# Performance work log

Hardware: AMD Instinct MI355X
Metric: run time of the kernel (lower is better)

The kernel has to match this reference:

```python
"""Hybrid streaming encoder step, YOCO-style dual path.

Layers 0..N_A-1: RMSNorm -> multi-scale retention (RetNet, chunkwise-recurrent, per-token causal) -> residual,
                 RMSNorm -> SwiGLU -> residual.
After layer N_A-1 the residual stream is RMSNorm-ed once and projected to ONE shared K/V (grouped, 4 kv heads)
and per-head log-forget values log f = log_sigmoid(w_f.x + b_f).
Layers N_A..DEPTH-1: RMSNorm -> query proj -> forgetting attention (FoX) over the shared K/V with logit bias
                 F[t]-F[s] (F = cumsum log f), per-token causal, 128-query blocks -> residual; RMSNorm -> SwiGLU -> residual.
Final RMSNorm.

Inputs:
  x_prompt   (BATCH, SEQ, D_MODEL)        first SEQ frames of BATCH new streams (positions 0..SEQ-1)
  x_sample   (DEC_BATCH, DEC_SEQ, D_MODEL) next frames of running streams (positions PAST_LEN..)
  state_ret  (N_A, DEC_BATCH, RET_HEADS, RET_DK, RET_DV)   retention state per A layer
  cache_k    (DEC_BATCH, PAST_LEN, FOX_KV_HEADS, FOX_HD)   shared keys
  cache_v    (DEC_BATCH, PAST_LEN, FOX_KV_HEADS, FOX_HD)   shared values
  cache_logf (DEC_BATCH, PAST_LEN, FOX_HEADS)              shared per-row log-forget values
  then weights.
Output tuple:
  (y_prompt (BATCH,SEQ,D), y_sample (DEC_BATCH,DEC_SEQ,D),
   ret_state_prompt (N_A,BATCH,H,DK,DV), k_prompt (BATCH,SEQ,KVH,HD), v_prompt (BATCH,SEQ,KVH,HD),
   logf_prompt (BATCH,SEQ,FOX_HEADS),
   ret_state_sample (N_A,DEC_BATCH,H,DK,DV), k_sample (DEC_BATCH,DEC_SEQ,KVH,HD), v_sample (DEC_BATCH,DEC_SEQ,KVH,HD),
   logf_sample (DEC_BATCH,DEC_SEQ,FOX_HEADS))
"""
import jax, jax.numpy as jnp
from jax import lax

D_MODEL = 2048
BATCH = 4
SEQ = 8192
DEPTH = 2
DEC_BATCH = 8
DEC_SEQ = 32
PAST_LEN = 1024

CHUNK = 64
N_A = DEPTH // 2
N_B = DEPTH - N_A
RET_HEADS = 8
RET_DK = D_MODEL // RET_HEADS
RET_DV = 2 * D_MODEL // RET_HEADS
RET_QK = RET_HEADS * RET_DK
RET_V = RET_HEADS * RET_DV
ROPE_BASE = 10000.0
FOX_HEADS = 16
FOX_HD = D_MODEL // FOX_HEADS
FOX_KV_HEADS = 4
FOX_GROUP = FOX_HEADS // FOX_KV_HEADS
Q_BLOCK = 128
D_FF = -(-8 * D_MODEL // (3 * 256)) * 256
NORM_EPS = 1e-6
GN_EPS = 1e-5


F32 = jnp.float32


def _rmsnorm(x, g):
    x32 = x.astype(F32)
    y = x32 * lax.rsqrt(jnp.mean(x32 * x32, axis=-1, keepdims=True) + NORM_EPS)
    return (y * g.astype(F32)).astype(x.dtype)


def _swiglu(xn, wg, wu, wd):
    return (jax.nn.silu(xn @ wg) * (xn @ wu)) @ wd


def _rope(x, pos):
    half = x.shape[-1] // 2
    inv = ROPE_BASE ** (-jnp.arange(half, dtype=F32) / half)
    ang = pos.astype(F32)[:, None] * inv[None, :]
    cos = jnp.cos(ang)[None, :, None, :]
    sin = jnp.sin(ang)[None, :, None, :]
    x1, x2 = x[..., :half], x[..., half:]
    return jnp.concatenate([x1 * cos - x2 * sin, x1 * sin + x2 * cos], axis=-1)


def _log_gamma():
    return jnp.log(1.0 - jnp.exp2(-5.0 - jnp.arange(RET_HEADS, dtype=F32)))


def _ret_chunk(S, q, k, v, lg):
    c = q.shape[1]
    idx = jnp.arange(c, dtype=F32)
    diff = idx[:, None] - idx[None, :]
    dmask = jnp.where(diff >= 0, jnp.exp(lg[:, None, None] * jnp.maximum(diff, 0.0)), 0.0)
    scores = jnp.einsum('blhd,bmhd->bhlm', q, k) * dmask[None]
    inner = jnp.einsum('bhlm,bmhe->blhe', scores, v)
    cross = jnp.einsum('blhd,bhde->blhe', q, S) * jnp.exp(lg[None, :] * (idx[:, None] + 1.0))[None, :, :, None]
    kw = jnp.exp(lg[None, :] * (c - 1.0 - idx)[:, None])
    S_new = jnp.exp(lg * c)[None, :, None, None] * S + jnp.einsum('blhd,blhe->bhde', k * kw[None, :, :, None], v)
    return S_new, inner + cross


def _retention(xn, S0, pos, w_in, w_o):
    B, L, _ = xn.shape
    proj = xn @ w_in
    q, k, v, g = jnp.split(proj, [RET_QK, 2 * RET_QK, 2 * RET_QK + RET_V], axis=-1)
    q = _rope(q.reshape(B, L, RET_HEADS, RET_DK).astype(F32), pos)
    k = _rope(k.reshape(B, L, RET_HEADS, RET_DK).astype(F32), pos) * (RET_DK ** -0.5)
    v = v.reshape(B, L, RET_HEADS, RET_DV).astype(F32)
    c = min(CHUNK, L)
    n = L // c
    def to_chunks(t):
        return t.reshape(B, n, c, *t.shape[2:]).swapaxes(0, 1)
    lg = _log_gamma()
    S_fin, o = lax.scan(lambda S, xs: _ret_chunk(S, xs[0], xs[1], xs[2], lg), S0.astype(F32),
                        (to_chunks(q), to_chunks(k), to_chunks(v)))
    o = o.swapaxes(0, 1).reshape(B, L, RET_HEADS, RET_DV)
    mu = jnp.mean(o, axis=-1, keepdims=True)
    var = jnp.mean(jnp.square(o - mu), axis=-1, keepdims=True)
    o = (o - mu) * lax.rsqrt(var + GN_EPS)
    o = o.reshape(B, L, RET_V) * jax.nn.silu(g.astype(F32))
    return o.astype(xn.dtype) @ w_o, S_fin


def _shared_kv(h, norm_kv, w_k, w_v, w_f, b_f):
    B, L, _ = h.shape
    hn = _rmsnorm(h, norm_kv)
    k = (hn @ w_k).reshape(B, L, FOX_KV_HEADS, FOX_HD)
    v = (hn @ w_v).reshape(B, L, FOX_KV_HEADS, FOX_HD)
    logf = jax.nn.log_sigmoid((hn @ w_f).astype(F32) + b_f.astype(F32))
    return k, v, logf


def _fox_block(q, fq, qpos, k, v, fk, kpos):
    s = jnp.einsum('bqkgd,bskd->bkgqs', q, k).astype(F32) * (FOX_HD ** -0.5)
    s = s + jnp.transpose(fq, (0, 2, 3, 1))[..., None] - jnp.transpose(fk, (0, 2, 3, 1))[..., None, :]
    mask = kpos[None, :] <= qpos[:, None]
    p = jax.nn.softmax(jnp.where(mask, s, -jnp.inf), axis=-1)
    return jnp.einsum('bkgqs,bskd->bqkgd', p.astype(v.dtype), v)


def _fox(xn, k, v, F, q_start, w_q, w_o):
    B, Lq, _ = xn.shape
    Lk = k.shape[1]
    q = (xn @ w_q).reshape(B, Lq, FOX_KV_HEADS, FOX_GROUP, FOX_HD)
    Fk = F.reshape(B, Lk, FOX_KV_HEADS, FOX_GROUP)
    Fq = Fk[:, q_start:]
    kpos = jnp.arange(Lk)
    qpos = q_start + jnp.arange(Lq)
    qblk = min(Q_BLOCK, Lq)
    nb = Lq // qblk
    def blocks(t):
        return t.reshape(B, nb, qblk, *t.shape[2:]).swapaxes(0, 1)
    o = lax.map(lambda a: _fox_block(a[0], a[1], a[2], k, v, Fk, kpos),
                (blocks(q), blocks(Fq), qpos.reshape(nb, qblk)))
    o = o.swapaxes(0, 1).reshape(B, Lq, FOX_HEADS * FOX_HD)
    return o @ w_o


def setup_inputs(seed: int = 0) -> dict:
    key = jax.random.key(seed)
    ks = jax.random.split(key, 24)
    def w(k, shape, fan_in):
        return jax.random.normal(k, shape, F32) * (fan_in ** -0.5)
    def gain(k, shape):
        return 1.0 + 0.02 * jax.random.normal(k, shape, F32)
    return {
        'x_prompt': jax.random.normal(ks[0], (BATCH, SEQ, D_MODEL), F32),
        'x_sample': jax.random.normal(ks[1], (DEC_BATCH, DEC_SEQ, D_MODEL), F32),
        'state_ret': 0.5 * jax.random.normal(ks[2], (N_A, DEC_BATCH, RET_HEADS, RET_DK, RET_DV), F32),
        'cache_k': jax.random.normal(ks[3], (DEC_BATCH, PAST_LEN, FOX_KV_HEADS, FOX_HD), F32),
        'cache_v': jax.random.normal(ks[4], (DEC_BATCH, PAST_LEN, FOX_KV_HEADS, FOX_HD), F32),
        'cache_logf': jax.nn.log_sigmoid(4.0 + jax.random.normal(ks[5], (DEC_BATCH, PAST_LEN, FOX_HEADS), F32)),
        'norm_mix': gain(ks[6], (DEPTH, D_MODEL)),
        'norm_ffn': gain(ks[7], (DEPTH, D_MODEL)),
        'norm_kv': gain(ks[8], (D_MODEL,)),
        'norm_final': gain(ks[9], (D_MODEL,)),
        'w_ret_in': w(ks[10], (N_A, D_MODEL, 2 * RET_QK + 2 * RET_V), D_MODEL),
        'w_ret_o': w(ks[11], (N_A, RET_V, D_MODEL), RET_V),
        'w_kv_k': w(ks[12], (D_MODEL, FOX_KV_HEADS * FOX_HD), D_MODEL),
        'w_kv_v': w(ks[13], (D_MODEL, FOX_KV_HEADS * FOX_HD), D_MODEL),
        'w_kv_f': w(ks[14], (D_MODEL, FOX_HEADS), D_MODEL),
        'b_kv_f': jnp.linspace(1.0, 6.0, FOX_HEADS, dtype=F32) + 0.1 * jax.random.normal(ks[15], (FOX_HEADS,), F32),
        'w_fox_q': w(ks[16], (N_B, D_MODEL, FOX_HEADS * FOX_HD), D_MODEL),
        'w_fox_o': w(ks[17], (N_B, FOX_HEADS * FOX_HD, D_MODEL), FOX_HEADS * FOX_HD),
        'w_ffn_gate': w(ks[18], (DEPTH, D_MODEL, D_FF), D_MODEL),
        'w_ffn_up': w(ks[19], (DEPTH, D_MODEL, D_FF), D_MODEL),
        'w_ffn_down': w(ks[20], (DEPTH, D_FF, D_MODEL), D_FF),
    }


def reference(x_prompt, x_sample, state_ret, cache_k, cache_v, cache_logf, norm_mix, norm_ffn, norm_kv,
              norm_final, w_ret_in, w_ret_o, w_kv_k, w_kv_v, w_kv_f, b_kv_f, w_fox_q, w_fox_o,
              w_ffn_gate, w_ffn_up, w_ffn_down):
    Bp, Lp, _ = x_prompt.shape
    Ls = x_sample.shape[1]
    past = cache_k.shape[1]
    pos_p = jnp.arange(Lp)
    pos_s = past + jnp.arange(Ls)
    hp, hs = x_prompt, x_sample
    S_p_list, S_s_list = [], []
    for layer in range(DEPTH):
        if layer < N_A:
            S0p = jnp.zeros((Bp, RET_HEADS, RET_DK, RET_DV), F32)
            yp, Sp = _retention(_rmsnorm(hp, norm_mix[layer]), S0p, pos_p, w_ret_in[layer], w_ret_o[layer])
            ys, Ss = _retention(_rmsnorm(hs, norm_mix[layer]), state_ret[layer], pos_s, w_ret_in[layer], w_ret_o[layer])
            S_p_list.append(Sp)
            S_s_list.append(Ss)
        else:
            if layer == N_A:
                k_p, v_p, lf_p = _shared_kv(hp, norm_kv, w_kv_k, w_kv_v, w_kv_f, b_kv_f)
                k_s, v_s, lf_s = _shared_kv(hs, norm_kv, w_kv_k, w_kv_v, w_kv_f, b_kv_f)
                F_p = jnp.cumsum(lf_p, axis=1)
                k_all = jnp.concatenate([cache_k.astype(k_s.dtype), k_s], axis=1)
                v_all = jnp.concatenate([cache_v.astype(v_s.dtype), v_s], axis=1)
                F_s = jnp.cumsum(jnp.concatenate([cache_logf.astype(F32), lf_s], axis=1), axis=1)
            j = layer - N_A
            yp = _fox(_rmsnorm(hp, norm_mix[layer]), k_p, v_p, F_p, 0, w_fox_q[j], w_fox_o[j])
            ys = _fox(_rmsnorm(hs, norm_mix[layer]), k_all, v_all, F_s, past, w_fox_q[j], w_fox_o[j])
        hp = hp + yp
        hs = hs + ys
        hp = hp + _swiglu(_rmsnorm(hp, norm_ffn[layer]), w_ffn_gate[layer], w_ffn_up[layer], w_ffn_down[layer])
        hs = hs + _swiglu(_rmsnorm(hs, norm_ffn[layer]), w_ffn_gate[layer], w_ffn_up[layer], w_ffn_down[layer])
    y_prompt = _rmsnorm(hp, norm_final)
    y_sample = _rmsnorm(hs, norm_final)
    ret_state_prompt = jnp.stack(S_p_list, axis=0)
    ret_state_sample = jnp.stack(S_s_list, axis=0)
    return (y_prompt, y_sample, ret_state_prompt, k_p, v_p, lf_p, ret_state_sample, k_s, v_s, lf_s)
```

## Files before the change

### kernel.hip

```cpp
#include <hip/hip_runtime.h>
#include <hip/hip_cooperative_groups.h>
#include <cstdio>
#include <cstdint>
namespace cg = cooperative_groups;
__device__ __forceinline__ int opaque_tid() { int t = threadIdx.x; asm volatile("" : "+v"(t)); return t; }
namespace pg8 {
#define PG8_LAS __attribute__((address_space(3)))
typedef unsigned short bf16_t;
typedef short bf16x8 __attribute__((ext_vector_type(8)));
typedef float f32x4 __attribute__((ext_vector_type(4)));
typedef unsigned u32x4 __attribute__((ext_vector_type(4)));
constexpr int BM = 256, BK = 64, HALF = 128, HTB = HALF * BK * 2  , STAGE_BYTES = 8 * HTB, NXCD = 8, WGM = 4;

__host__ __device__ __forceinline__ int lds_byte(int r, int c) { const int st = (r >> 4) * 2 + (c >> 5), rr = r & 15, cc = c & 31, ob = rr * 64 + cc * 2; return st * 1024 + (ob ^ (((ob >> 9) & 1) << 5)); }
__host__ __device__ __forceinline__ void stage_rc(int b, int& R, int& C) { const int st = b / 1024, sb = b % 1024, swz = sb ^ (((sb >> 9) & 1) << 5); R = (st >> 1) * 16 + swz / 64; C = (st & 1) * 32 + (swz % 64) / 2; }
__host__ __device__ __forceinline__ int perm32(int rho) { const int n = rho >> 4, i = rho & 15; return 8 * (i >> 2) + 4 * n + (i & 3); }

struct Unit { int pm, pn; };
struct Gemm { const bf16_t* A; const bf16_t* Bt; int M, N, K, lda; };

struct StaticOrder {
    int nM, nN, nwg, G, c;
    __host__ __device__ void init(int M, int N, int G_, int c_) { nM = M / BM; nN = N / BM; nwg = nM * nN; G = G_; c = c_; }
    __host__ __device__ bool next(int i, Unit& u) const {
// ... 471 lines not shown
        HALF_STEP(pB0, pB1, mnB, alB, pA0, pA1, alA, t, 1, 0, 0);
        HALF_STEP(pA0, pA1, mnA, alA, pB0, pB1, alB, t + 1, 0, 1, 1);
    }
    const bool even = (NT & 1) == 0;
    if (even) { SBAR(); qkt<1, SK>(pB0, pB1, K_lds, r32, hi, S.qr, ACT(NT - 1)); SBAR(); }
#define QROW(e) (nxt.Q + (size_t)(wid * QBLK + r32) * D + ((e) >> 1) * 16 + hi * 8 + ((e) & 1) * 4)
    if constexpr (F32) { SLOAD_F((const float*)nxt.K, kbn); SBAR();
#pragma unroll
        for (int e = 0; e < 8; ++e) S.tq[e] = *(const f32x4*)QROW(e); }
    else { SLOAD_H(nxt.K, nxt.V, nxt.FB, kbn); SBAR();
#pragma unroll
        for (int d0 = 0; d0 < 8; ++d0) S.qr[d0] = load8<TIn>(nxt.Q + (size_t)(wid * QBLK + r32) * QS + d0 * 16 + hi * 8); }
    SBAR();
    finishSM(pA0, pA1, alA, l_reg, pa0, pa1, pa2, pa3); SBAR();
    if constexpr (F32) {
#pragma unroll
        for (int e = 8; e < 16; ++e) S.tq[e] = *(const f32x4*)QROW(e); SBAR(); }
#undef QROW
    pv_tile<0, SK>(o, vb0, pa0, pa1, pa2, pa3, ACT(even ? NT - 2 : NT - 1));
    if (even) { MASKT(pB0, pB1, NT - 1); partialSM(pB0, pB1, m_reg, mnB, alB); __syncthreads(); RESC(alB);
        finishSM(pB0, pB1, alB, l_reg, pa0, pa1, pa2, pa3); SBAR(); pv_tile<1, SK>(o, vb0, pa0, pa1, pa2, pa3, ACT(NT - 1)); }
    SBAR(); SEAM_K0();
    if (hi == 0) li_l[r32] = l_reg; asm volatile("s_waitcnt lgkmcnt(0)" ::: "memory");
    float rli[16];
#pragma unroll
    for (int r = 0; r < 16; ++r) rli[r] = __builtin_amdgcn_rcpf(li_l[crow(r, hi)]);
    TOut* Ow = cur.O + (size_t)(wid * QBLK) * OS;
#pragma unroll
    for (int r = 0; r < 16; ++r) { const int orow = crow(r, hi);
#pragma unroll
        for (int d0 = 0; d0 < 4; ++d0) { const float v = o[d0][r] * rli[r];
            if constexpr (same_t<TOut, float>::v) { Ow[(size_t)orow * OS + d0 * 32 + r32] = v; }
            else { const float vn = __shfl_xor(v, 1);
                   if ((r32 & 1) == 0) *(unsigned*)(Ow + (size_t)orow * OS + d0 * 32 + r32) = cvtpk(v, vn); } } }
    if constexpr (F32) {
#pragma unroll
        for (int d0 = 0; d0 < 8; ++d0) S.qr[d0] = pack8(S.tq[2 * d0], S.tq[2 * d0 + 1]); }
    __syncthreads();
#undef RESC
#undef KBASE
#undef ACT
#undef MASKT
#undef SEAM_K0
#undef HALF_STEP
}
#undef ROW
#undef VMW
#undef VMWN
#undef SLOAD_H
#undef SWRITE_HK
#undef SWRITE_HV
#undef SWRITE_H
#undef SLOAD_F
#undef SWRITE_KF
#undef SWRITE_VF

__host__ __device__ inline int swa_nramp(int nqb, int W, int qoff) { const int t = W - 1 - qoff; const int n = t < 0 ? 0 : t / QB + 1; return n > nqb ? nqb : n; }
__host__ __device__ inline int swa_nx(int nqb, int nramp, int order) { return (order & ORDER_PAIRED) ? (nramp + 1) / 2 + (nqb - nramp) : nqb; }
struct SwaItem { int bh, qb0, qb1; };
__device__ __forceinline__ SwaItem swa_decode(int L, int nb, int nh, int nhkv, int nqb, int nx, int nramp, int order) {
    const int G = nh / nhkv; SwaItem it; int x;
    if ((order & ORDER_XCD) && (nb * nhkv) % 8 == 0) { const int xcd = L & 7, k = L >> 3, per = G * nx, gi = k / per, r = k - gi * per;
        it.bh = (gi * 8 + xcd) * G + r / nx; x = r % nx; }
    else { it.bh = L / nx; x = L - it.bh * nx; }
    if (order & ORDER_PAIRED) { const int ns = nqb - nramp;
        if (x < ns) { it.qb0 = it.qb1 = nqb - 1 - x; } else { it.qb0 = x - ns; it.qb1 = nramp - 1 - it.qb0; } }
    else { it.qb0 = it.qb1 = ((order & 3) == ORDER_REVERSED) ? nqb - 1 - x : x; }
    return it;
}
typedef unsigned short bf16;
__device__ __forceinline__ BlockRef<bf16, bf16> mk_ref(const SwaItem& it, int pass, const bf16* Q, const bf16* K, const bf16* V, bf16* O, const float* FB) {
    const int qb = pass ? it.qb1 : it.qb0, b = it.bh >> 4, h = it.bh & 15, kvh = h >> 2;
    BlockRef<bf16, bf16> r;
    r.Q = Q + ((size_t)b * 8192 + (size_t)qb * QB) * QS + h * 128; r.O = O + ((size_t)b * 8192 + (size_t)qb * QB) * OS + h * 128;
    r.K = K + (size_t)b * 8192 * KS + kvh * 128; r.V = V + (size_t)b * 8192 * KS + kvh * 128; r.FB = FB + (size_t)it.bh * 8192; r.P0 = qb * QB;
    return r;
}
__device__ __forceinline__ void attn_phase(char* lds, const bf16* Q, const bf16* K, const bf16* V, bf16* O, const float* FB) {
    constexpr int nb = 4, nh = 16, nhkv = 4, nqb = 32, W = 8192, order = ORDER_PAIRED | ORDER_XCD;
    const int nramp = swa_nramp(nqb, W, 0), nx = swa_nx(nqb, nramp, order), total = nx * nb * nh, stride = gridDim.x;
    int L = blockIdx.x; if (L >= total) return;
    SwaItem it = swa_decode(L, nb, nh, nhkv, nqb, nx, nramp, order); int pass = 0;
    BlockRef<bf16, bf16> cur = mk_ref(it, 0, Q, K, V, O, FB);
    Seam<bf16> S;
    causal_swa_prime<bf16, bf16>(cur, W, lds, S);
    for (;;) {
        const bool more_pass = pass == 0 && it.qb1 != it.qb0, more_item = L + stride < total, last = !more_pass && !more_item;
        SwaItem itn = it; int passn = pass + 1, Ln = L;
        if (!more_pass) { passn = 0; Ln = more_item ? L + stride : L; itn = swa_decode(Ln, nb, nh, nhkv, nqb, nx, nramp, order); }
        const BlockRef<bf16, bf16> nxt = last ? cur : mk_ref(itn, passn, Q, K, V, O, FB);
        causal_swa_block<bf16, bf16>(cur, nxt, 8192, W, lds, S);
        if (last) break;
        cur = nxt; it = itn; pass = passn; L = Ln;
    }
}
}
constexpr size_t WS_WIN = 0, WS_WRO = 50331648, WS_WGU0 = 67108864, WS_WGU1 = 113246208, WS_WDN0 = 159383552, WS_WDN1 = 182452224,
                 WS_WO = 205520896, WS_WKVF = 213909504  , WS_COS = 227540992, WS_SIN = 231735296, WS_FB = 235929600, WS_FS = WS_FB + 2097152, WS_SSQ = WS_FS + 540672  , WS_BAR = WS_SSQ + 396288  ,
                 WS_BIG = 239075328;
constexpr size_t SZ_ROWS2K = (size_t)TALL * DM * 2;
constexpr size_t BIG_XN = 0, BIG_ACT = SZ_ROWS2K, BIG_HKV = BIG_ACT + (size_t)TALL * DFF * 2, BIG_KB = BIG_HKV + SZ_ROWS2K, BIG_VB = BIG_KB + (size_t)TP * 512 * 2,
                 BIG_KALL = BIG_VB + (size_t)TP * 512 * 2, BIG_VALL = BIG_KALL + (size_t)8 * LKS * 512 * 2, BIG_END = BIG_VALL + (size_t)8 * LKS * 512 * 2;
static_assert(BIG_END <= (size_t)TALL * NPROJ * 2, "layer-1 buffers fit in the PROJ region");
constexpr size_t WS_END = WS_BIG + (size_t)TALL * NPROJ * 2;
static_assert(WS_END <= (size_t)1073741824, "workspace fits 1 GiB");
constexpr size_t OUT_Y = 0, OUT_SP = 67633152, OUT_KP = 71827456, OUT_VP = 88604672, OUT_LFP = 105381888, OUT_SS = 105906176, OUT_KS = 114294784, OUT_VS = 114425856, OUT_LFS = 114556928;
constexpr int NWAVES = 8, LDS_BYTES = 149504;

struct Params { const float* in[21]; float* out; unsigned char* ws; };

__device__ __forceinline__ float wave_sum(float v) {
#pragma unroll
    for (int o = 1; o < 64; o <<= 1) v += __shfl_xor(v, o);
    return v;
}
__device__ __forceinline__ float bf2f(unsigned short b) { return __uint_as_float(((unsigned)b) << 16); }
__device__ __forceinline__ unsigned pk2(float lo, float hi) { return pg8::cvt_pk_bf16(lo, hi); }

__device__ __forceinline__ void transpose_item(const float* W, int K, int N, bf16_t* WT, int k0, int n0, int drow0, LAS float* scr, int lane, const float* gain = nullptr) {
    float wv[32];
#pragma unroll
    for (int i = 0; i < 32; ++i) { const int kk = 2 * i + (lane >> 5); wv[i] = W[(size_t)(k0 + kk) * N + n0 + (lane & 31)] * (gain ? gain[k0 + kk] : 1.f); }
#pragma unroll
    for (int i = 0; i < 32; ++i) { const int kk = 2 * i + (lane >> 5); scr[kk * 33 + (lane & 31)] = wv[i]; }
    asm volatile("s_waitcnt lgkmcnt(0)" ::: "memory");
    const int c = lane & 7;
#pragma unroll
    for (int j = 0; j < 4; ++j) { const int n = (lane >> 3) + 8 * j; const LAS float* s = scr + (8 * c) * 33 + n;
        u32x4 o; o.x = pk2(s[0 * 33], s[1 * 33]); o.y = pk2(s[2 * 33], s[3 * 33]); o.z = pk2(s[4 * 33], s[5 * 33]); o.w = pk2(s[6 * 33], s[7 * 33]);
        *(u32x4*)(WT + (size_t)(drow0 + n) * K + k0 + 8 * c) = o; }
    asm volatile("s_waitcnt lgkmcnt(0)" ::: "memory");
}
__device__ __forceinline__ void tr_plain(const float* W, int K, int N, bf16_t* WT, int row_off, LAS float* scr, int item, int lane, const float* gain = nullptr) {
    const int nblk = N / 32, kb = item / nblk, nb = item % nblk; transpose_item(W, K, N, WT, 64 * kb, 32 * nb, row_off + 32 * nb, scr, lane, gain);
}
__device__ __forceinline__ void tr_gu(const float* W, bf16_t* WT, int up, LAS float* scr, int item, int lane, const float* gain) {
    const int nblk = DFF / 32, kb = item / nblk, nb = item % nblk, n0 = 32 * nb; transpose_item(W, DM, DFF, WT, 64 * kb, n0, (n0 >> 7) * 256 + up * 128 + (n0 & 127), scr, lane, gain);
}
template <int MODE  >
__device__ __forceinline__ void rms_row(const float* xrow, const float* g1, bf16_t* o1, const float* g2, bf16_t* o2, float* of, int lane) {
    const f32x4* xr = (const f32x4*)xrow + lane;
    f32x4 v[8]; float s = 0.f;
#pragma unroll
    for (int j = 0; j < 8; ++j) { v[j] = xr[64 * j]; s += (v[j].x * v[j].x + v[j].y * v[j].y) + (v[j].z * v[j].z + v[j].w * v[j].w); }
    const float rs = 1.0f / sqrtf(wave_sum(s) * (1.f / DM) + 1e-6f);
#pragma unroll
    for (int j = 0; j < 8; ++j) { const f32x4 ga = ((const f32x4*)g1)[64 * j + lane]; const f32x4 y = v[j] * rs;
        if (MODE == 2) { ((f32x4*)of)[64 * j + lane] = y * ga; }
        else { u32x2 w; w.x = pk2(y.x * ga.x, y.y * ga.y); w.y = pk2(y.z * ga.z, y.w * ga.w); ((u32x2*)o1)[64 * j + lane] = w;
            if (MODE == 1) { const f32x4 gb = ((const f32x4*)g2)[64 * j + lane]; u32x2 w2; w2.x = pk2(y.x * gb.x, y.y * gb.y); w2.y = pk2(y.z * gb.z, y.w * gb.w); ((u32x2*)o2)[64 * j + lane] = w2; } } }
}

namespace ret {
constexpr int QOFF = 0, KOFF = 33792, STOFF = 67584, VOFF = 101376, POFF = 110592, RS = 528, VS = 144;
typedef short v4i16_t __attribute__((ext_vector_type(4)));
__device__ __forceinline__ bf16x8 frag_rm(const LAS char* base, int stride, int i0, int k0, int fr, int fq) { return *(const LAS bf16x8*)(base + (i0 + fr) * stride + (k0 + 8 * fq) * 2); }
__device__ __forceinline__ s16x4 tr4(const LAS char* p) { return __builtin_bit_cast(s16x4, __builtin_amdgcn_ds_read_tr16_b64_v4i16((LAS v4i16_t*)p)); }
__device__ __forceinline__ bf16x8 frag_tr(const LAS char* base, int stride, int k0, int i0, int fr, int fq) {
    const LAS char* p = base + (k0 + 8 * fq + (fr >> 2)) * stride + (i0 + 4 * (fr & 3)) * 2;
    const s16x4 a = tr4(p), b = tr4(p + 4 * stride);
    return (bf16x8){a[0], a[1], a[2], a[3], b[0], b[1], b[2], b[3]};
}
#define MFMA16(X, Y, C) __builtin_amdgcn_mfma_f32_16x16x32_bf16(X, Y, C, 0, 0, 0)
__device__ __forceinline__ void ret_item(LAS char* lds, const bf16_t* pin, bf16_t* pout  , int nchunks, int c, int h, int es, const float* S0, float* Sout) {
    const int tid = opaque_tid(), wid = __builtin_amdgcn_readfirstlane(tid >> 6), lane = tid & 63, fr = lane & 15, fq = lane >> 4, lt = wid >> 1, half = wid & 1;
    const float lg2 = __log2f(1.0f - exp2f(-5.0f - (float)h)), gam = exp2f(lg2), gc1 = exp2f(lg2 * (float)(c - 1));
    f32x4 accT[8];
    const int eT = 16 * lt + fr;
#pragma unroll
    for (int i = 0; i < 8; ++i) { const int d0 = 16 * (8 * half + i) + 4 * fq;
#pragma unroll
        for (int r = 0; r < 4; ++r) accT[i][r] = S0 ? S0[(size_t)(d0 + r) * 512 + es * 64 + eT] : 0.f;
        u32x2 w; w.x = pk2(accT[i][0], accT[i][1]); w.y = pk2(accT[i][2], accT[i][3]); *(LAS u32x2*)(lds + STOFF + eT * RS + d0 * 2) = w; }
    u32x4 rq[4], rk[4], rv;
    const bf16_t* gq = pin + h * 256; const bf16_t* gk = pin + 2048 + h * 256; const bf16_t* gv = pin + 4096 + h * 512 + es * 64;
#define RET_LOAD(n) do { _Pragma("unroll") for (int i = 0; i < 4; ++i) { const int p = tid + 512 * i, row = p >> 5, ch = p & 31; const size_t go = (size_t)((n) * 64 + row) * NPROJ + ch * 8; \
            if (row < c) { rq[i] = *(const u32x4*)(gq + go); rk[i] = *(const u32x4*)(gk + go); } else { rq[i] = (u32x4){0u, 0u, 0u, 0u}; rk[i] = (u32x4){0u, 0u, 0u, 0u}; } } \
        { const int row = tid >> 3, ch = tid & 7; if (row < c) rv = *(const u32x4*)(gv + (size_t)((n) * 64 + row) * NPROJ + ch * 8); else rv = (u32x4){0u, 0u, 0u, 0u}; } } while (0)
    RET_LOAD(0);
    for (int n = 0; n < nchunks; ++n) {
#pragma unroll
        for (int i = 0; i < 4; ++i) { const int p = tid + 512 * i, row = p >> 5, ch = p & 31; *(LAS u32x4*)(lds + QOFF + row * RS + ch * 16) = rq[i]; *(LAS u32x4*)(lds + KOFF + row * RS + ch * 16) = rk[i]; }
        *(LAS u32x4*)(lds + VOFF + (tid >> 3) * VS + (tid & 7) * 16) = rv;
        if (n + 1 < nchunks) RET_LOAD(n + 1);
        __syncthreads();
        f32x4 accS[2], accC[2];
#pragma unroll
        for (int j = 0; j < 2; ++j) { accS[j] = (f32x4){0.f, 0.f, 0.f, 0.f}; accC[j] = (f32x4){0.f, 0.f, 0.f, 0.f}; }
#pragma unroll
        for (int ks = 0; ks < 8; ++ks) { const int k0 = 32 * ks;
            const bf16x8 yq = frag_rm(lds + QOFF, RS, 16 * lt, k0, fr, fq);
#pragma unroll
            for (int j = 0; j < 2; ++j) { const bf16x8 xk = frag_rm(lds + KOFF, RS, 16 * (2 * half + j), k0, fr, fq); accS[j] = MFMA16(xk, yq, accS[j]); }
#pragma unroll
            for (int j = 0; j < 2; ++j) { const bf16x8 xs = frag_rm(lds + STOFF, RS, 16 * (2 * half + j), k0, fr, fq); accC[j] = MFMA16(xs, yq, accC[j]); } }
        const int lrow = 16 * lt + fr;
#pragma unroll
        for (int j = 0; j < 2; ++j) { const int m0 = 16 * (2 * half + j) + 4 * fq; f32x4 s = accS[j];
#pragma unroll
            for (int r = 0; r < 4; ++r) s[r] = (m0 + r <= lrow) ? s[r] : 0.f;
            u32x2 w; w.x = pk2(s[0], s[1]); w.y = pk2(s[2], s[3]); *(LAS u32x2*)(lds + POFF + lrow * VS + m0 * 2) = w; }
        __syncthreads();
        f32x4 accO[2];
#pragma unroll
        for (int j = 0; j < 2; ++j) accO[j] = accC[j] * gam;
#pragma unroll
        for (int ks = 0; ks < 2; ++ks) { const int k0 = 32 * ks;
            const bf16x8 yp = frag_rm(lds + POFF, VS, 16 * lt, k0, fr, fq);
#pragma unroll
            for (int j = 0; j < 2; ++j) { const bf16x8 xv = frag_tr(lds + VOFF, VS, k0, 16 * (2 * half + j), fr, fq); accO[j] = MFMA16(xv, yp, accO[j]); } }
        if (lrow < c) {
#pragma unroll
            for (int j = 0; j < 2; ++j) { u32x2 w; w.x = pk2(accO[j][0], accO[j][1]); w.y = pk2(accO[j][2], accO[j][3]);
                *(u32x2*)(pout + (size_t)(n * 64 + lrow) * 4096 + h * 512 + es * 64 + 16 * (2 * half + j) + 4 * fq) = w; } }
#pragma unroll
        for (int i = 0; i < 8; ++i) accT[i] = accT[i] * gam;
#pragma unroll
        for (int ks = 0; ks < 2; ++ks) { const int k0 = 32 * ks;
            const bf16x8 yv = frag_tr(lds + VOFF, VS, k0, 16 * lt, fr, fq);
#pragma unroll
            for (int i = 0; i < 8; ++i) { const bf16x8 xk = frag_tr(lds + KOFF, RS, k0, 16 * (8 * half + i), fr, fq); accT[i] = MFMA16(xk, yv, accT[i]); } }
#pragma unroll
        for (int i = 0; i < 8; ++i) { accT[i] = accT[i] * gc1; const int d0 = 16 * (8 * half + i) + 4 * fq;
            u32x2 w; w.x = pk2(accT[i][0], accT[i][1]); w.y = pk2(accT[i][2], accT[i][3]); *(LAS u32x2*)(lds + STOFF + eT * RS + d0 * 2) = w; }
        __syncthreads();
    }
#undef RET_LOAD
#pragma unroll
    for (int i = 0; i < 8; ++i) { const int d0 = 16 * (8 * half + i) + 4 * fq;
#pragma unroll
        for (int r = 0; r < 4; ++r) Sout[(size_t)(d0 + r) * 512 + es * 64 + eT] = accT[i][r]; }
}
}
__device__ __forceinline__ void sample_attn(LAS char* lds, const bf16_t* QBp, const bf16_t* KALL, const bf16_t* VALL, const float* FS, bf16_t* AO) {
    const int tid = opaque_tid(), wid = __builtin_amdgcn_readfirstlane(tid >> 6), lane = tid & 63;
    LAS float* qf = (LAS float*)(lds + wid * 5120); LAS float* pf = qf + 128;
    const int gw = blockIdx.x * NWAVES + wid, NGW = gridDim.x * NWAVES;
    for (int item = gw; item < 8 * 16 * 32; item += NGW) {
        const int b = item >> 9, h = (item >> 5) & 15, qi = item & 31, kvh = h >> 2, qpos = PASTL + qi, row = TP + b * 32 + qi;
        const bf16_t* q = QBp + (size_t)row * DM + h * 128;
        qf[lane] = bf2f(q[lane]); qf[lane + 64] = bf2f(q[lane + 64]);
        asm volatile("s_waitcnt lgkmcnt(0)" ::: "memory");
        const float* F = FS + (size_t)(b * 16 + h) * LKS; const float Fq = F[qpos];
        const bf16_t* Kb = KALL + (size_t)b * LKS * 512 + kvh * 128; const bf16_t* Vb = VALL + (size_t)b * LKS * 512 + kvh * 128;
        float mx = -1e30f;
#pragma unroll 1
        for (int t = 0; t < 17; ++t) { const int j = lane + 64 * t; float s = -__builtin_inff();
            if (j <= qpos) { const u32x4* kr = (const u32x4*)(Kb + (size_t)j * 512); float a = 0.f; u32x4 kvv[16];
#pragma unroll
                for (int c8 = 0; c8 < 16; ++c8) kvv[c8] = kr[c8];
#pragma unroll
                for (int c8 = 0; c8 < 16; ++c8) { const u32x4 kv = kvv[c8]; const LAS f32x4* qq = (const LAS f32x4*)(qf + 8 * c8); const f32x4 q0 = qq[0], q1 = qq[1];
                    a += __uint_as_float(kv.x << 16) * q0.x + __uint_as_float(kv.x & 0xffff0000u) * q0.y + __uint_as_float(kv.y << 16) * q0.z + __uint_as_float(kv.y & 0xffff0000u) * q0.w
                       + __uint_as_float(kv.z << 16) * q1.x + __uint_as_float(kv.z & 0xffff0000u) * q1.y + __uint_as_float(kv.w << 16) * q1.z + __uint_as_float(kv.w & 0xffff0000u) * q1.w; }
                s = a * 0.08838834764831845f + (Fq - F[j]); }
            pf[j] = s; mx = fmaxf(mx, s); }
#pragma unroll
        for (int o = 1; o < 64; o <<= 1) mx = fmaxf(mx, __shfl_xor(mx, o));
        float sum = 0.f;
#pragma unroll 1
        for (int t = 0; t < 17; ++t) { const float p = __expf(pf[lane + 64 * t] - mx); sum += p; pf[lane + 64 * t] = p; }
        sum = wave_sum(sum);
        asm volatile("s_waitcnt lgkmcnt(0)" ::: "memory");
        float oa[8];
#pragma unroll
        for (int e = 0; e < 8; ++e) oa[e] = 0.f;
        const int kg = lane >> 4, dg = lane & 15;
        for (int j = 0; j < PASTL + 32; j += 32) {
            u32x4 vv[8]; float p[8];
#pragma unroll
            for (int u = 0; u < 8; ++u) { vv[u] = *(const u32x4*)(Vb + (size_t)(j + 4 * u + kg) * 512 + 8 * dg); p[u] = pf[j + 4 * u + kg]; }
#pragma unroll
            for (int u = 0; u < 8; ++u) { const unsigned w4[4] = {vv[u].x, vv[u].y, vv[u].z, vv[u].w};
#pragma unroll
                for (int e = 0; e < 4; ++e) { oa[2 * e] += p[u] * __uint_as_float(w4[e] << 16); oa[2 * e + 1] += p[u] * __uint_as_float(w4[e] & 0xffff0000u); } } }
#pragma unroll
        for (int e = 0; e < 8; ++e) { oa[e] += __shfl_xor(oa[e], 16); oa[e] += __shfl_xor(oa[e], 32); }
        const float inv = 1.0f / sum;
        if (kg == 0) { u32x4 w; w.x = pk2(oa[0] * inv, oa[1] * inv); w.y = pk2(oa[2] * inv, oa[3] * inv); w.z = pk2(oa[4] * inv, oa[5] * inv); w.w = pk2(oa[6] * inv, oa[7] * inv);
            *(u32x4*)(AO + (size_t)row * DM + h * 128 + 8 * dg) = w; }
        asm volatile("s_waitcnt lgkmcnt(0)" ::: "memory");
    }
}

#define XB_TMO      128
#define XB_XCNT(j)  (256  + 64 * (j))
#define XB_XSUB(j)  (1280 + 64 * (j))
#define XB_XGEN(j)  (2304 + 64 * (j))
#define XB_TOP      3328
#define XB_TOPGEN   3392
#define XCD_BAR_WORDS 3456
#define XB_SPIN_CAP (1u << 18)

__device__ __forceinline__ unsigned xb_ld(unsigned* p)              { return __hip_atomic_load(p, __ATOMIC_RELAXED, __HIP_MEMORY_SCOPE_AGENT); }
__device__ __forceinline__ unsigned xb_add(unsigned* p, unsigned v) { return __hip_atomic_fetch_add(p, v, __ATOMIC_RELAXED, __HIP_MEMORY_SCOPE_AGENT); }
__device__ __forceinline__ unsigned xb_xcc_id() { return (unsigned)__builtin_amdgcn_s_getreg((3 << 11) | 20) & 0xFu; }
#define XB_SPIN(cond, bar) do { unsigned _sp = 0; while (cond) { __builtin_amdgcn_s_sleep(1); \
    if ((++_sp & 255u) == 0u) { if (xb_ld(&(bar)[XB_TMO])) break; if (_sp > XB_SPIN_CAP) { atomicAdd(&(bar)[XB_TMO], 1u); break; } } } } while (0)

struct XcdBarrier {
    unsigned* bar; unsigned x;
    volatile LAS unsigned* st;
};

__device__ __forceinline__ XcdBarrier xcd_barrier_post(unsigned* bar, volatile LAS unsigned* st) {
    XcdBarrier b; b.bar = bar; b.x = xb_xcc_id(); b.st = st;
    if (threadIdx.x == 0) (void)xb_add(&bar[XB_XCNT(b.x)], 1u);
    return b;
}
__device__ __forceinline__ void xcd_barrier_complete(unsigned* bar, unsigned x, unsigned& nloc, unsigned& nx) {
    const unsigned G = gridDim.x * gridDim.y * gridDim.z;
    unsigned sum, cnt, mine, sp = 0u;
    for (;;) {
        sum = 0u; cnt = 0u; mine = 0u;
#pragma unroll
        for (unsigned j = 0; j < 16; ++j) { const unsigned c = xb_ld(&bar[XB_XCNT(j)]); sum += c; cnt += (c > 0u) ? 1u : 0u; mine = (j == x) ? c : mine; }
        if (sum == G) break;
        __builtin_amdgcn_s_sleep(1);
        if ((++sp & 255u) == 0u) { if (xb_ld(&bar[XB_TMO])) break; if (sp > XB_SPIN_CAP) { atomicAdd(&bar[XB_TMO], 1u); break; } }
    }
    nloc = mine > 0u ? mine : 1u; nx = cnt > 0u ? cnt : 1u;
}

__device__ __forceinline__ void xcd_barrier(const XcdBarrier& b) {
    asm volatile("s_waitcnt vmcnt(0)" ::: "memory");
    __syncthreads();
    if (threadIdx.x == 0) {
        unsigned* bar = b.bar;
        __builtin_amdgcn_s_waitcnt(0);
        unsigned nloc = b.st[0], nx = b.st[1];
        if (nloc == 0u) { xcd_barrier_complete(bar, b.x, nloc, nx); b.st[0] = nloc; b.st[1] = nx; }
        const unsigned old = xb_add(&bar[XB_XSUB(b.x)], 1u);
        const unsigned gen = old / nloc;
        if (old + 1u == (gen + 1u) * nloc) {
            __builtin_amdgcn_fence(__ATOMIC_RELEASE, "agent");
            asm volatile("s_waitcnt vmcnt(0)" ::: "memory");
            const unsigned og = xb_add(&bar[XB_TOP], 1u);
            const unsigned tg = og / nx;
            if (og + 1u == (tg + 1u) * nx) xb_add(&bar[XB_TOPGEN], 1u);
            else XB_SPIN(xb_ld(&bar[XB_TOPGEN]) == tg, bar);
            __builtin_amdgcn_fence(__ATOMIC_ACQUIRE, "agent");
            xb_add(&bar[XB_XGEN(b.x)], 1u);
            asm volatile("s_waitcnt vmcnt(0)" ::: "memory");
        } else {
            XB_SPIN(xb_ld(&bar[XB_XGEN(b.x)]) == gen, bar);
            __builtin_amdgcn_fence(__ATOMIC_ACQUIRE, "agent");
            asm volatile("s_waitcnt vmcnt(0)" ::: "memory");
        }
    }
    __syncthreads();
}

#define KARG(i) ((unsigned char*)(((const volatile __attribute__((address_space(4))) unsigned long long*)__builtin_amdgcn_kernarg_segment_ptr())[i]))
#define INF(i) ((const float*)KARG(i))
#define OUTP ((float*)KARG(21))
#define WSP (KARG(22))
#define BIGP (KARG(22) + WS_BIG)
#define PH_IDS const int tid = opaque_tid(), lane = tid & 63, wave = __builtin_amdgcn_readfirstlane(tid >> 6); const int G = gridDim.x, gw = blockIdx.x * NWAVES + wave, NGW = G * NWAVES; const size_t gt = (size_t)blockIdx.x * 512 + tid, NGT = (size_t)G * 512; (void)lane; (void)gw; (void)NGW; (void)gt; (void)NGT

__device__ __forceinline__ void ph_prologue(LAS unsigned char* lds) {
    PH_IDS; unsigned char* ws = WSP;
    bf16_t* WIN = (bf16_t*)(ws + WS_WIN); bf16_t* WKVF = (bf16_t*)(ws + WS_WKVF);
    LAS float* scr = (LAS float*)(lds + wave * 16384);
    constexpr int I0 = 32 * 384;
    for (int it = gw; it < I0; it += NGW) tr_plain(INF(10), DM, NPROJ, WIN, 0, scr, it, lane);
    { const float* wf = INF(14); const float* nkv = INF(8);
      for (size_t i = gt; i < (size_t)256 * DM; i += NGT) { const int r = (int)(i >> 11), k = (int)(i & 2047); WKVF[(size_t)(1024 + r) * DM + k] = r < 16 ? (bf16_t)(pk2(wf[k * 16 + r] * nkv[k], 0.f) & 0xffffu) : (bf16_t)0; }
      float* ssq = (float*)(ws + WS_SSQ); for (size_t i = gt; i < (size_t)3 * TALL; i += NGT) ssq[i] = 0.f; }
    { float* COS = (float*)(ws + WS_COS); float* SIN = (float*)(ws + WS_SIN);
      for (size_t i = gt; i < (size_t)SEQ * 128; i += NGT) { const int pos = (int)(i >> 7), d = (int)(i & 127);
        const float inv = exp2f(-(float)d * (13.287712379549449f / 128.f));
        const double rev = (double)pos * (double)inv * 0.15915494309189535; const float fr = (float)(rev - __builtin_floor(rev));
        COS[i] = __builtin_amdgcn_cosf(fr); SIN[i] = __builtin_amdgcn_sinf(fr); } }
    { const float* x_p = INF(0); const float* x_s = INF(1); const float* nm = INF(6); bf16_t* XN0 = (bf16_t*)OUTP;
      for (int m = gw; m < TALL; m += NGW) rms_row<0>(m < TP ? x_p + (size_t)m * DM : x_s + (size_t)(m - TP) * DM, nm, XN0 + (size_t)m * DM, nullptr, nullptr, nullptr, lane); }
}
template <int JOB> __device__ __forceinline__ void ph_conv(LAS unsigned char* lds) {
    const int tid = opaque_tid(), lane = tid & 63, wave = __builtin_amdgcn_readfirstlane(tid >> 6);
    const int G = gridDim.x, first = G > 160 ? (JOB == 1 ? 48 : JOB == 3 ? 141 : 44) : 0;
    if ((int)blockIdx.x < first) return;
// ... 198 lines not shown
```

Measured before the change: 9.835 ms.

## Keep retention Q fragments in registers and XOR-swizzle K/state LDS tiles

In the retention chunk kernel, each wave now loads its Q rows straight from global memory into registers as MFMA operand fragments, prefetched one chunk ahead, and Q is no longer staged through LDS. The K and state tiles switch from a padded 528-byte row stride to a 512-byte stride with an XOR swizzle of 16-byte columns, and matching swizzled row and transposed read helpers are added. This cuts LDS traffic and footprint and is meant to avoid bank conflicts without padding. The cost is higher register pressure from eight extra bf16x8 Q fragments per lane, which could lower occupancy.

```diff
diff --git a/kernel.hip b/kernel.hip
--- a/kernel.hip
+++ b/kernel.hip
@@ -647,13 +647,19 @@
 }
 
 namespace ret {
-constexpr int QOFF = 0, KOFF = 33792, STOFF = 67584, VOFF = 101376, POFF = 110592, RS = 528, VS = 144;
+constexpr int KOFF = 0, STOFF = 32768, VOFF = 65536, POFF = 74752, VS = 144;
 typedef short v4i16_t __attribute__((ext_vector_type(4)));
 __device__ __forceinline__ bf16x8 frag_rm(const LAS char* base, int stride, int i0, int k0, int fr, int fq) { return *(const LAS bf16x8*)(base + (i0 + fr) * stride + (k0 + 8 * fq) * 2); }
+__device__ __forceinline__ bf16x8 frag_sw(const LAS char* base, int i0, int k0, int fr, int fq) { return *(const LAS bf16x8*)(base + (i0 + fr) * 512 + ((((k0 >> 3) + fq) ^ fr) << 4)); }
 __device__ __forceinline__ s16x4 tr4(const LAS char* p) { return __builtin_bit_cast(s16x4, __builtin_amdgcn_ds_read_tr16_b64_v4i16((LAS v4i16_t*)p)); }
 __device__ __forceinline__ bf16x8 frag_tr(const LAS char* base, int stride, int k0, int i0, int fr, int fq) {
     const LAS char* p = base + (k0 + 8 * fq + (fr >> 2)) * stride + (i0 + 4 * (fr & 3)) * 2;
     const s16x4 a = tr4(p), b = tr4(p + 4 * stride);
+    return (bf16x8){a[0], a[1], a[2], a[3], b[0], b[1], b[2], b[3]};
+}
+__device__ __forceinline__ bf16x8 frag_tr_sw(const LAS char* base, int k0, int i0, int fr, int fq) {
+    const int m = k0 + 8 * fq + (fr >> 2), d = i0 + 4 * (fr & 3);
+    const s16x4 a = tr4(base + m * 512 + ((((d >> 3) ^ (m & 15))) << 4) + (d & 7) * 2), b = tr4(base + (m + 4) * 512 + ((((d >> 3) ^ ((m + 4) & 15))) << 4) + (d & 7) * 2);
     return (bf16x8){a[0], a[1], a[2], a[3], b[0], b[1], b[2], b[3]};
 }
 #define MFMA16(X, Y, C) __builtin_amdgcn_mfma_f32_16x16x32_bf16(X, Y, C, 0, 0, 0)
@@ -666,16 +672,18 @@
     for (int i = 0; i < 8; ++i) { const int d0 = 16 * (8 * half + i) + 4 * fq;
 #pragma unroll
         for (int r = 0; r < 4; ++r) accT[i][r] = S0 ? S0[(size_t)(d0 + r) * 512 + es * 64 + eT] : 0.f;
-        u32x2 w; w.x = pk2(accT[i][0], accT[i][1]); w.y = pk2(accT[i][2], accT[i][3]); *(LAS u32x2*)(lds + STOFF + eT * RS + d0 * 2) = w; }
-    u32x4 rq[4], rk[4], rv;
-    const bf16_t* gq = pin + h * 256; const bf16_t* gk = pin + 2048 + h * 256; const bf16_t* gv = pin + 4096 + h * 512 + es * 64;
-#define RET_LOAD(n) do { _Pragma("unroll") for (int i = 0; i < 4; ++i) { const int p = tid + 512 * i, row = p >> 5, ch = p & 31; const size_t go = (size_t)((n) * 64 + row) * NPROJ + ch * 8; \
-            if (row < c) { rq[i] = *(const u32x4*)(gq + go); rk[i] = *(const u32x4*)(gk + go); } else { rq[i] = (u32x4){0u, 0u, 0u, 0u}; rk[i] = (u32x4){0u, 0u, 0u, 0u}; } } \
+        u32x2 w; w.x = pk2(accT[i][0], accT[i][1]); w.y = pk2(accT[i][2], accT[i][3]); *(LAS u32x2*)(lds + STOFF + eT * 512 + (((d0 >> 3) ^ fr) << 4) + (d0 & 7) * 2) = w; }
+    u32x4 rk[4], rv; bf16x8 yq[8];
+    const bf16_t* gq = pin + h * 256 + (size_t)eT * NPROJ + 8 * fq; const bf16_t* gk = pin + 2048 + h * 256; const bf16_t* gv = pin + 4096 + h * 512 + es * 64;
+    const bool qok = eT < c;
+#define RET_LOADQ(n) do { _Pragma("unroll") for (int ks = 0; ks < 8; ++ks) yq[ks] = qok ? *(const bf16x8*)(gq + (size_t)(n) * 64 * NPROJ + 32 * ks) : (bf16x8){0, 0, 0, 0, 0, 0, 0, 0}; } while (0)
+#define RET_LOAD(n) do { _Pragma("unroll") for (int i = 0; i < 4; ++i) { const int p = tid + 512 * i, row = p >> 5, ch = p & 31; \
+            if (row < c) rk[i] = *(const u32x4*)(gk + (size_t)((n) * 64 + row) * NPROJ + ch * 8); else rk[i] = (u32x4){0u, 0u, 0u, 0u}; } \
         { const int row = tid >> 3, ch = tid & 7; if (row < c) rv = *(const u32x4*)(gv + (size_t)((n) * 64 + row) * NPROJ + ch * 8); else rv = (u32x4){0u, 0u, 0u, 0u}; } } while (0)
-    RET_LOAD(0);
+    RET_LOAD(0); RET_LOADQ(0);
     for (int n = 0; n < nchunks; ++n) {
 #pragma unroll
-        for (int i = 0; i < 4; ++i) { const int p = tid + 512 * i, row = p >> 5, ch = p & 31; *(LAS u32x4*)(lds + QOFF + row * RS + ch * 16) = rq[i]; *(LAS u32x4*)(lds + KOFF + row * RS + ch * 16) = rk[i]; }
+        for (int i = 0; i < 4; ++i) { const int p = tid + 512 * i, row = p >> 5, ch = p & 31; *(LAS u32x4*)(lds + KOFF + row * 512 + ((ch ^ (row & 15)) << 4)) = rk[i]; }
         *(LAS u32x4*)(lds + VOFF + (tid >> 3) * VS + (tid & 7) * 16) = rv;
         if (n + 1 < nchunks) RET_LOAD(n + 1);
         __syncthreads();
@@ -684,17 +692,17 @@
         for (int j = 0; j < 2; ++j) { accS[j] = (f32x4){0.f, 0.f, 0.f, 0.f}; accC[j] = (f32x4){0.f, 0.f, 0.f, 0.f}; }
 #pragma unroll
         for (int ks = 0; ks < 8; ++ks) { const int k0 = 32 * ks;
-            const bf16x8 yq = frag_rm(lds + QOFF, RS, 16 * lt, k0, fr, fq);
-#pragma unroll
-            for (int j = 0; j < 2; ++j) { const bf16x8 xk = frag_rm(lds + KOFF, RS, 16 * (2 * half + j), k0, fr, fq); accS[j] = MFMA16(xk, yq, accS[j]); }
-#pragma unroll
-            for (int j = 0; j < 2; ++j) { const bf16x8 xs = frag_rm(lds + STOFF, RS, 16 * (2 * half + j), k0, fr, fq); accC[j] = MFMA16(xs, yq, accC[j]); } }
-        const int lrow = 16 * lt + fr;
-#pragma unroll
-        for (int j = 0; j < 2; ++j) { const int m0 = 16 * (2 * half + j) + 4 * fq; f32x4 s = accS[j];
-#pragma unroll
-            for (int r = 0; r < 4; ++r) s[r] = (m0 + r <= lrow) ? s[r] : 0.f;
-            u32x2 w; w.x = pk2(s[0], s[1]); w.y = pk2(s[2], s[3]); *(LAS u32x2*)(lds + POFF + lrow * VS + m0 * 2) = w; }
+#pragma unroll
+            for (int j = 0; j < 2; ++j) { const bf16x8 xk = frag_sw(lds + KOFF, 16 * (2 * half + j), k0, fr, fq); accS[j] = MFMA16(xk, yq[ks], accS[j]); }
+#pragma unroll
+            for (int j = 0; j < 2; ++j) { const bf16x8 xs = frag_sw(lds + STOFF, 16 * (2 * half + j), k0, fr, fq); accC[j] = MFMA16(xs, yq[ks], accC[j]); } }
+        if (n + 1 < nchunks) RET_LOADQ(n + 1);
+        const int lrow = eT;
+#pragma unroll
+        for (int j = 0; j < 2; ++j) { const int m0 = 16 * (2 * half + j) + 4 * fq; f32x4 sv = accS[j];
+#pragma unroll
+            for (int r = 0; r < 4; ++r) sv[r] = (m0 + r <= lrow) ? sv[r] : 0.f;
+            u32x2 w; w.x = pk2(sv[0], sv[1]); w.y = pk2(sv[2], sv[3]); *(LAS u32x2*)(lds + POFF + lrow * VS + m0 * 2) = w; }
         __syncthreads();
         f32x4 accO[2];
 #pragma unroll
@@ -714,13 +722,14 @@
         for (int ks = 0; ks < 2; ++ks) { const int k0 = 32 * ks;
             const bf16x8 yv = frag_tr(lds + VOFF, VS, k0, 16 * lt, fr, fq);
 #pragma unroll
-            for (int i = 0; i < 8; ++i) { const bf16x8 xk = frag_tr(lds + KOFF, RS, k0, 16 * (8 * half + i), fr, fq); accT[i] = MFMA16(xk, yv, accT[i]); } }
+            for (int i = 0; i < 8; ++i) { const bf16x8 xk = frag_tr_sw(lds + KOFF, k0, 16 * (8 * half + i), fr, fq); accT[i] = MFMA16(xk, yv, accT[i]); } }
 #pragma unroll
         for (int i = 0; i < 8; ++i) { accT[i] = accT[i] * gc1; const int d0 = 16 * (8 * half + i) + 4 * fq;
-            u32x2 w; w.x = pk2(accT[i][0], accT[i][1]); w.y = pk2(accT[i][2], accT[i][3]); *(LAS u32x2*)(lds + STOFF + eT * RS + d0 * 2) = w; }
+            u32x2 w; w.x = pk2(accT[i][0], accT[i][1]); w.y = pk2(accT[i][2], accT[i][3]); *(LAS u32x2*)(lds + STOFF + eT * 512 + (((d0 >> 3) ^ fr) << 4) + (d0 & 7) * 2) = w; }
         __syncthreads();
     }
 #undef RET_LOAD
+#undef RET_LOADQ
 #pragma unroll
     for (int i = 0; i < 8; ++i) { const int d0 = 16 * (8 * half + i) + 4 * fq;
 #pragma unroll
```

New measurement: 9.791 ms. About the same (-0.4%).
